# Kernel optimization log

Measured on AMD Instinct MI355X. Metric: run time of the kernel, lower is better.

## Reference

```python
import math
import jax, jax.numpy as jnp
from jax import lax

D_MODEL = 1024
BATCH = 16
SEQ = 2048
DEPTH = 4

HEAD_DIM = 64
N_HEADS = D_MODEL // HEAD_DIM
N_KV_HEADS = 4
GROUP = N_HEADS // N_KV_HEADS
HQ = N_HEADS * HEAD_DIM
HKV = N_KV_HEADS * HEAD_DIM
N_A_LAYERS = DEPTH // 2
N_B_LAYERS = DEPTH - N_A_LAYERS
SWA_WINDOW = 128
Q_BLOCK = 128
N_BRANCH = 3
CMP_LEN = 32
CMP_STRIDE = 16
CMP_HIDDEN = 256
SEL_BLOCK = 64
SEL_TOP = 8
SEL_FORCE_LOCAL = 2
SEL_CHUNK = 32
NSA_WINDOW = 512
NUM_BUCKETS = 32
MAX_DISTANCE = 128
EPS = 1e-6
NEG = -1e30
FORCE_BONUS = 1e6
A_IN = 2 * HQ + 2 * HKV
B_IN = HQ + N_BRANCH * N_HEADS + N_BRANCH * HQ


def rms_norm(x, g):
    xf = x.astype(jnp.float32)
    xf = xf * lax.rsqrt(jnp.mean(xf * xf, axis=-1, keepdims=True) + EPS)
    return (xf * g.astype(jnp.float32)).astype(x.dtype)


def t5_bucket(dist):
    d = jnp.maximum(dist, 0)
    max_exact = NUM_BUCKETS // 2
    large = max_exact + (jnp.log(jnp.maximum(d, 1).astype(jnp.float32) / max_exact)
                         / math.log(MAX_DISTANCE / max_exact)
                         * (NUM_BUCKETS - max_exact)).astype(jnp.int32)
    large = jnp.minimum(large, NUM_BUCKETS - 1)
    return jnp.where(d < max_exact, d, large)


def head_bias(table, dist):
    b = table[t5_bucket(dist)]
    b = jnp.moveaxis(b, -1, 0)
    return b.reshape(N_KV_HEADS, GROUP, *dist.shape)


def banded_attention(q, k, v, window, table, sink):
    B_, S = q.shape[0], q.shape[1]
    nb = S // Q_BLOCK
    n_prev = -(-(window - 1) // Q_BLOCK)
    pad = n_prev * Q_BLOCK
    span = pad + Q_BLOCK
    kp = jnp.pad(k, ((0, 0), (pad, 0), (0, 0), (0, 0)))
    vp = jnp.pad(v, ((0, 0), (pad, 0), (0, 0), (0, 0)))
    scale = HEAD_DIM ** -0.5

    def block(i):
        start = i * Q_BLOCK
        qb = lax.dynamic_slice_in_dim(q, start, Q_BLOCK, axis=1)
        kb = lax.dynamic_slice_in_dim(kp, start, span, axis=1)
        vb = lax.dynamic_slice_in_dim(vp, start, span, axis=1)
        qpos = start + jnp.arange(Q_BLOCK)
        kpos = start - pad + jnp.arange(span)
        dist = qpos[:, None] - kpos[None, :]
        mask = (dist >= 0) & (dist < window) & (kpos[None, :] >= 0)
        logits = jnp.einsum('bqhgd,bkhd->bhgqk', qb, kb,
                            preferred_element_type=jnp.float32) * scale
        logits = jnp.where(mask, logits + head_bias(table, dist), NEG)
        if sink is None:
            p = jax.nn.softmax(logits, axis=-1)
        else:
            s = sink.astype(jnp.float32)[None, :, :, None, None]
            m = jnp.maximum(jnp.max(logits, axis=-1, keepdims=True), s)
            e = jnp.exp(logits - m)
            p = e / (jnp.sum(e, axis=-1, keepdims=True) + jnp.exp(s - m))
        return jnp.einsum('bhgqk,bkhd->bqhgd', p.astype(v.dtype), vb)

    out = lax.map(block, jnp.arange(nb))
    return out.transpose(1, 0, 2, 3, 4, 5).reshape(q.shape)


def swa_layer(x, norm_g, w_in, q_gain, k_gain, sink, w_out, table):
    B_, S, _ = x.shape
    proj = rms_norm(x, norm_g) @ w_in
    q = rms_norm(proj[..., :HQ].reshape(B_, S, N_KV_HEADS, GROUP, HEAD_DIM), q_gain)
    k = rms_norm(proj[..., HQ:HQ + HKV].reshape(B_, S, N_KV_HEADS, HEAD_DIM), k_gain)
    v = proj[..., HQ + HKV:HQ + 2 * HKV].reshape(B_, S, N_KV_HEADS, HEAD_DIM)
    z = proj[..., HQ + 2 * HKV:]
    o = banded_attention(q, k, v, SWA_WINDOW, table, sink.reshape(N_KV_HEADS, GROUP))
    o = o.reshape(B_, S, HQ) * jax.nn.silu(z)
    return x + o @ w_out


def compress(t, pos_emb, w1, w2):
    B_, S = t.shape[0], t.shape[1]
    r = CMP_LEN // CMP_STRIDE
    chunks = t.reshape(B_, S // CMP_STRIDE, CMP_STRIDE, N_KV_HEADS, HEAD_DIM)
    n_cmp = S // CMP_STRIDE - r + 1
    blocks = jnp.concatenate([chunks[:, j:j + n_cmp] for j in range(r)], axis=2)
    blocks = blocks + pos_emb[:, None, :]
    flat = blocks.transpose(0, 1, 3, 2, 4).reshape(B_, n_cmp, N_KV_HEADS, CMP_LEN * HEAD_DIM)
    return jax.nn.silu(flat @ w1) @ w2


def nsa_shared_kv(x, norm_g, w_kv, k_gain, cmp_k_pos, cmp_k_w1, cmp_k_w2,
                  cmp_v_pos, cmp_v_w1, cmp_v_w2):
    B_, S, _ = x.shape
    kv = (rms_norm(x, norm_g) @ w_kv).reshape(B_, S, 2 * N_BRANCH, N_KV_HEADS, HEAD_DIM)
    k_cmp = rms_norm(compress(kv[:, :, 0], cmp_k_pos, cmp_k_w1, cmp_k_w2), k_gain[0])
    v_cmp = compress(kv[:, :, 1], cmp_v_pos, cmp_v_w1, cmp_v_w2)
    k_slc = rms_norm(kv[:, :, 2], k_gain[1])
    v_slc = kv[:, :, 3]
    k_win = rms_norm(kv[:, :, 4], k_gain[2])
    v_win = kv[:, :, 5]
    return k_cmp, v_cmp, k_slc, v_slc, k_win, v_win


def selected_attention(q, k, v, sel_idx, table):
    B_, S = q.shape[0], q.shape[1]
    nsel = S // SEL_BLOCK
    n_top = sel_idx.shape[-1]
    n_keys = n_top * SEL_BLOCK
    kb = k.reshape(B_, nsel, SEL_BLOCK, N_KV_HEADS, HEAD_DIM).transpose(0, 3, 1, 2, 4)
    kb = kb.reshape(B_, N_KV_HEADS, nsel, SEL_BLOCK * HEAD_DIM)
    vb = v.reshape(B_, nsel, SEL_BLOCK, N_KV_HEADS, HEAD_DIM).transpose(0, 3, 1, 2, 4)
    vb = vb.reshape(B_, N_KV_HEADS, nsel, SEL_BLOCK * HEAD_DIM)
    table_t = table.reshape(NUM_BUCKETS, N_KV_HEADS, GROUP).transpose(1, 0, 2)
    head_idx = jnp.arange(N_KV_HEADS)[None, :, None, None]
    offs = jnp.arange(SEL_BLOCK)
    scale = HEAD_DIM ** -0.5

    def chunk(c):
        start = c * SEL_CHUNK
        qc = lax.dynamic_slice_in_dim(q, start, SEL_CHUNK, axis=1)
        ic = lax.dynamic_slice_in_dim(sel_idx, start, SEL_CHUNK, axis=2)
        flat = ic.reshape(B_, N_KV_HEADS, SEL_CHUNK * n_top, 1)
        kg = jnp.take_along_axis(kb, flat, axis=2).reshape(B_, N_KV_HEADS, SEL_CHUNK, n_keys, HEAD_DIM)
        vg = jnp.take_along_axis(vb, flat, axis=2).reshape(B_, N_KV_HEADS, SEL_CHUNK, n_keys, HEAD_DIM)
        kpos = (ic[..., None] * SEL_BLOCK + offs).reshape(B_, N_KV_HEADS, SEL_CHUNK, n_keys)
        dist = (start + jnp.arange(SEL_CHUNK))[None, None, :, None] - kpos
        logits = jnp.einsum('bqhgd,bhqkd->bhgqk', qc, kg,
                            preferred_element_type=jnp.float32) * scale
        bias = jnp.moveaxis(table_t[head_idx, t5_bucket(dist)], -1, 2)
        logits = jnp.where((dist >= 0)[:, :, None], logits + bias, NEG)
        p = jax.nn.softmax(logits, axis=-1)
        return jnp.einsum('bhgqk,bhqkd->bqhgd', p.astype(v.dtype), vg)

    out = lax.map(chunk, jnp.arange(S // SEL_CHUNK))
    return out.transpose(1, 0, 2, 3, 4, 5).reshape(q.shape)


def nsa_layer(x, norm_g, w_in, q_gain, w_out, table, k_cmp, v_cmp, k_slc, v_slc, k_win, v_win):
    B_, S, _ = x.shape
    proj = rms_norm(x, norm_g) @ w_in
    q = rms_norm(proj[..., :HQ].reshape(B_, S, N_KV_HEADS, GROUP, HEAD_DIM), q_gain)
    gate_logits = proj[..., HQ:HQ + N_BRANCH * N_HEADS].reshape(B_, S, N_BRANCH, N_HEADS)
    z = proj[..., HQ + N_BRANCH * N_HEADS:].reshape(B_, S, N_BRANCH, N_HEADS, HEAD_DIM)
    pos = jnp.arange(S)
    scale = HEAD_DIM ** -0.5

    n_cmp = k_cmp.shape[1]
    cmp_start = jnp.arange(n_cmp) * CMP_STRIDE
    dist_c = pos[:, None] - (cmp_start + CMP_LEN - 1)[None, :]
    valid_c = dist_c >= 0
    logits = jnp.einsum('bshgd,bchd->bhgsc', q, k_cmp,
                        preferred_element_type=jnp.float32) * scale
    logits = jnp.where(valid_c, logits + head_bias(table, dist_c), NEG)
    p_cmp = jax.nn.softmax(logits, axis=-1) * valid_c
    o_cmp = jnp.einsum('bhgsc,bchd->bshgd', p_cmp.astype(v_cmp.dtype), v_cmp)

    nsel = S // SEL_BLOCK
    sel_start = jnp.arange(nsel) * SEL_BLOCK
    overlap = ((cmp_start[:, None] < sel_start[None, :] + SEL_BLOCK)
               & (cmp_start[:, None] + CMP_LEN > sel_start[None, :])).astype(jnp.float32)
    imp = jnp.einsum('bhsc,cj->bhsj', p_cmp.sum(axis=2), overlap)
    blk = jnp.arange(nsel)
    causal = sel_start[None, :] <= pos[:, None]
    rel_blk = (pos // SEL_BLOCK)[:, None] - blk[None, :]
    forced = (blk[None, :] == 0) | ((rel_blk >= 0) & (rel_blk < SEL_FORCE_LOCAL))
    score = jnp.where(causal, imp + jnp.where(forced, FORCE_BONUS, 0.0), NEG)
    _, sel_idx = lax.top_k(score, min(SEL_TOP, nsel))
    o_slc = selected_attention(q, k_slc, v_slc, sel_idx, table)

    o_win = banded_attention(q, k_win, v_win, NSA_WINDOW, table, None)

    o_all = jnp.stack([o_cmp, o_slc, o_win], axis=2).reshape(B_, S, N_BRANCH, N_HEADS, HEAD_DIM)
    o = jnp.einsum('bschd,bsch->bshd', o_all * jax.nn.silu(z), jax.nn.sigmoid(gate_logits))
    return x + o.reshape(B_, S, HQ) @ w_out


def setup_inputs(seed: int = 0) -> dict:
    key = jax.random.key(seed)
    ks = jax.random.split(key, 24)
    f32 = jnp.float32
    nrm = lambda k, shape, s: jax.random.normal(k, shape, f32) * s
    return {
        "x": nrm(ks[0], (BATCH, SEQ, D_MODEL), 1.0),
        "rel_table": nrm(ks[1], (NUM_BUCKETS, N_HEADS), 0.5),
        "a_norm": 1.0 + nrm(ks[2], (N_A_LAYERS, D_MODEL), 0.02),
        "a_w_in": nrm(ks[3], (N_A_LAYERS, D_MODEL, A_IN), D_MODEL ** -0.5),
        "a_q_gain": 1.0 + nrm(ks[4], (N_A_LAYERS, HEAD_DIM), 0.02),
        "a_k_gain": 1.0 + nrm(ks[5], (N_A_LAYERS, HEAD_DIM), 0.02),
        "a_sink": nrm(ks[6], (N_A_LAYERS, N_HEADS), 1.0),
# ... rest of the reference not shown
```

## Files before the change

kernel.hip:

```cpp
#include <hip/hip_runtime.h>
#include <hip/hip_cooperative_groups.h>
#include <cstdio>
#include <cstdint>
#include <cstring>
namespace cg = cooperative_groups;
#ifndef PROBE_MODE
#define PROBE_MODE 0
#endif

#define LAS __attribute__((address_space(3)))
typedef unsigned short bf16_t;
typedef short bf16x8 __attribute__((ext_vector_type(8)));
typedef short s16x4 __attribute__((ext_vector_type(4)));
typedef float f32x4 __attribute__((ext_vector_type(4)));
typedef float f32x2 __attribute__((ext_vector_type(2)));
typedef unsigned u32x4 __attribute__((ext_vector_type(4)));
typedef unsigned u32x2 __attribute__((ext_vector_type(2)));
typedef __bf16 bf16x2_t __attribute__((ext_vector_type(2)));
typedef _Float16 h16x2 __attribute__((ext_vector_type(2)));
typedef _Float16 h16x8 __attribute__((ext_vector_type(8)));

constexpr int NTHR = 512;
constexpr int T_ = 32768, S_ = 2048, NB_ = 16, D_ = 1024;
constexpr int A_IN = 2560, B_INP = 4352  , KVW = 1536, KVB_N = KVW + 4096  ;
// ... 164 lines not shown
            for (int i = 0; i < 4; ++i) v[rr][i] = *(const f32x4*)(p.x + (size_t)(r0 + rr) * D_ + i * 256 + lane * 4);
#pragma unroll
        for (int rr = 0; rr < 2; ++rr) {
            bf16_t* xb = (bf16_t*)(p.ws + WS_XB) + (size_t)(r0 + rr) * D_;
            float ss = 0.f;
#pragma unroll
            for (int i = 0; i < 4; ++i) {
                ss += v[rr][i][0] * v[rr][i][0] + v[rr][i][1] * v[rr][i][1] + v[rr][i][2] * v[rr][i][2] + v[rr][i][3] * v[rr][i][3];
                u32x2 w; w[0] = pack2h(v[rr][i][0], v[rr][i][1]); w[1] = pack2h(v[rr][i][2], v[rr][i][3]);
                *(u32x2*)(xb + i * 256 + lane * 4) = w;
            }
#pragma unroll
            for (int o = 32; o >= 1; o >>= 1) ss += __shfl_xor(ss, o);
            if (lane == 0) ((float*)(p.ws + WS_PART))[r0 + rr] = ss;
        }
    }
    for (int i = bid * NTHR + tid; i < 15 * T_ / 4; i += nblk * NTHR) ((f32x4*)(p.ws + WS_PART) + T_ / 4)[i] = (f32x4){0.f, 0.f, 0.f, 0.f};
}

namespace pg8 {
#define PG8_LAS __attribute__((address_space(3)))
constexpr int BM = 256, BK = 64, HALF = 128, HTB = HALF * BK * 2  , STAGE_BYTES = 8 * HTB, NXCD = 8, WGM = 8;
constexpr int PART_OFF = STAGE_BYTES + 256, GAIN_OFF = PART_OFF + 16384;
__host__ __device__ __forceinline__ int lds_byte(int r, int c) { const int st = (r >> 4) * 2 + (c >> 5), rr = r & 15, cc = c & 31, ob = rr * 64 + cc * 2; return st * 1024 + (ob ^ (((ob >> 9) & 1) << 5)); }
__host__ __device__ __forceinline__ void stage_rc(int b, int& R, int& C) { const int st = b / 1024, sb = b % 1024, swz = sb ^ (((sb >> 9) & 1) << 5); R = (st >> 1) * 16 + swz / 64; C = (st & 1) * 32 + (swz % 64) / 2; }
__host__ __device__ __forceinline__ int perm32(int rho) { const int n = rho >> 4, i = rho & 15; return 8 * (i >> 2) + 4 * n + (i & 3); }
struct Unit { int pm, pn; };
struct Gemm { const bf16_t* A; const bf16_t* Bt; int M, N, K; };
struct StaticOrder {
    int nM, nN, nwg, G, c;
    __host__ __device__ void init(int M, int N, int G_, int c_) { nM = M / BM; nN = N / BM; nwg = nM * nN; G = G_; c = c_; }
    __host__ __device__ bool next(int i, Unit& u) const {
        const long L = (long)i * G + c; if (L >= nwg) return false;
        int wgid = (int)L; { const int q = nwg / NXCD, r = nwg % NXCD, xcd = wgid % NXCD, off = wgid / NXCD; wgid = (xcd < r ? xcd * (q + 1) : r * (q + 1) + (xcd - r) * q) + off; }
        const int nig = WGM * nN, gid = wgid / nig, fm = gid * WGM, gsz = (nM - fm) < WGM ? (nM - fm) : WGM;
        u.pm = fm + ((wgid % nig) % gsz); u.pn = (wgid % nig) / gsz; return true;
    }
    __device__ __forceinline__ void a_ready(const Unit&) const {}
    __device__ __forceinline__ void done(const Unit&) const {}
};
struct ALinear { int lda;
    __device__ __forceinline__ size_t base(int pm) const { return (size_t)pm * 256 * lda * 2; }
    __device__ __forceinline__ size_t hstep() const { return (size_t)128 * lda * 2; }
    __device__ __forceinline__ size_t kstep() const { return 128; }
    __device__ __forceinline__ int rowstride() const { return lda; } };
struct ACmp { int colbase;
    __device__ __forceinline__ size_t base(int pm) const { const int bh = 2 * pm; return ((size_t)(bh >> 2) * S_ * KVW + colbase + (bh & 3) * 64) * 2; }
    __device__ __forceinline__ size_t hstep() const { return 128; }
    __device__ __forceinline__ size_t kstep() const { return (size_t)KVW * 2; }
    __device__ __forceinline__ int rowstride() const { return 16 * KVW; } };

template <bool F16> __device__ __forceinline__ f32x4 mma16(bf16x8 b, bf16x8 a, f32x4 c) {
    if constexpr (F16) return __builtin_amdgcn_mfma_f32_16x16x32_f16(__builtin_bit_cast(h16x8, b), __builtin_bit_cast(h16x8, a), c, 0, 0, 0);
    else return __builtin_amdgcn_mfma_f32_16x16x32_bf16(b, a, c, 0, 0, 0);
}
template <class Epi, class Sched, class AFn, bool ALIGN_EPI = false, bool SP2 = false, bool F16 = false>
__device__ __forceinline__ void gemm_phase(PG8_LAS unsigned char* lds, const Gemm g, const Sched& S, const Epi& E, const AFn& AF) {
    const int tid = ::opaque_tid(), wid = __builtin_amdgcn_readfirstlane(tid >> 6), lane = tid & 63, wr = wid >> 2, wc = wid & 3, fr = lane & 15, fq = lane >> 4;
    const int K = g.K, nt = K / BK;
    unsigned voffA[2], voffB[2];
#pragma unroll
    for (int i = 0; i < 2; ++i) { int R, C; stage_rc(tid * 16 + i * 8192, R, C); const int Rb = Epi::PERM ? ((R & ~31) + perm32(R & 31)) : R;
        voffA[i] = (unsigned)(R * AF.rowstride() + C) * 2u; voffB[i] = (unsigned)(Rb * K + C) * 2u; }
    const size_t kstepB = (size_t)(BK * 2), kstepA = AF.kstep();
    const size_t hstepB = (size_t)HALF * K * 2, hstepA = AF.hstep();
    const size_t tstepB = 2 * hstepB;
    const unsigned ldsw = (unsigned)wid * 1024u;
    const int aoff = lds_byte(wr * 64 + fr, fq * 8), boff = lds_byte(wc * 32 + fr, fq * 8);
#define PG8_SA(b, h) (((b) * 2 + (h)) * HTB)
#define PG8_SB(b, h) ((4 + (b) * 2 + (h)) * HTB)
#define PG8_STAGE(bufoff, gbase, voff) do { _Pragma("unroll") for (int _i = 0; _i < 2; ++_i) \
        __builtin_amdgcn_global_load_lds((const unsigned*)((const char*)(gbase) + (voff)[_i]), (PG8_LAS unsigned*)(lds + (bufoff) + ldsw + _i * 8192), 16, 0, 0); } while (0)
#define PG8_LDA(dst, b, h) do { _Pragma("unroll") for (int m = 0; m < 4; ++m) _Pragma("unroll") for (int k = 0; k < 2; ++k) dst[m][k] = *(const PG8_LAS bf16x8*)(lds + PG8_SA(b, h) + aoff + m * 2048 + k * 1024); } while (0)
#define PG8_LDB(dst, b, h) do { _Pragma("unroll") for (int n = 0; n < 2; ++n) _Pragma("unroll") for (int k = 0; k < 2; ++k) dst[n][k] = *(const PG8_LAS bf16x8*)(lds + PG8_SB(b, h) + boff + n * 2048 + k * 1024); } while (0)
#define PG8_MMA(ai, bj, At, Bt) do { __builtin_amdgcn_s_setprio(1); _Pragma("unroll") for (int m = 0; m < 4; ++m) _Pragma("unroll") for (int n = 0; n < 2; ++n) _Pragma("unroll") for (int k = 0; k < 2; ++k) \
        acc[ai][bj][m][n] = mma16<F16>(Bt[n][k], At[m][k], acc[ai][bj][m][n]); __builtin_amdgcn_s_setprio(0); } while (0)
#define PG8_WAIT_V(n) asm volatile("s_waitcnt vmcnt(" #n ")" ::: "memory")
#define PG8_WAIT_L(n) asm volatile("s_waitcnt lgkmcnt(" #n ")" ::: "memory")
#define PG8_BAR __builtin_amdgcn_s_barrier()
#define PG8_SCHED __builtin_amdgcn_sched_barrier(0)
    Unit cur, nxt; int ui = 0;
    if (!S.next(0, cur)) return;
    if constexpr (Epi::LDSAUX) E.fill_gains(lds, tid);
    int pend = 0;
    f32x4 acc[2][2][4][2];
#pragma unroll
    for (int a = 0; a < 2; ++a)
#pragma unroll
        for (int b = 0; b < 2; ++b)
#pragma unroll
            for (int m = 0; m < 4; ++m)
#pragma unroll
                for (int n = 0; n < 2; ++n) acc[a][b][m][n] = (f32x4){0.f, 0.f, 0.f, 0.f};
    bf16x8 At[4][2], B0[2][2], B1[2][2];
    const char* cA = (const char*)g.A + AF.base(cur.pm); const char* cB = (const char*)g.Bt + (size_t)cur.pn * tstepB;
    S.a_ready(cur);
    if constexpr (SP2) {
// ... 69 lines not shown
#pragma unroll
                    for (int n = 0; n < 2; ++n) acc[a][b][m][n] = (f32x4){0.f, 0.f, 0.f, 0.f};
        cur = nxt; cA = nA; cB = nB; ++ui;
        if constexpr (ALIGN_EPI) { if (wr == 1) PG8_BAR; }
    }
    PG8_WAIT_V(0);
    if constexpr (!ALIGN_EPI) { if (wr == 0) PG8_BAR; }
    PG8_BAR;
    if constexpr (Epi::AFTER_DRAIN) { E.fused(acc, cur, wr, wc, fr, fq, lds, wid, lane); S.done(cur); }
#undef PG8_SA
#undef PG8_SB
#undef PG8_STAGE
#undef PG8_LDA
#undef PG8_LDB
#undef PG8_MMA
#undef PG8_WAIT_V
#undef PG8_WAIT_L
#undef PG8_BAR
#undef PG8_SCHED
}

}

enum { M_PLAIN = 0, M_NORM = 1, M_SIGM = 2, M_SKIP = 3, M_SILUB = 4, M_NORMZ = 5  , M_PLAINZ = 6, M_NORMQ = 7   };
struct GroupInfo { int mode; bf16_t* dst; int ld; const float* aux; float* fdst; int auxidx; };

template <class GroupFn>
struct EpiProj {
    static constexpr bool PERM = false, AFTER_DRAIN = false, LDSAUX = GroupFn::LDSAUX;
    const float* part;
    GroupFn gf;
    __device__ __forceinline__ void fill_gains(PG8_LAS unsigned char* lds, int tid) const {
        if (tid < 256) { const float* gp = gf.gainp(tid >> 6); if (gp) ((PG8_LAS float*)(lds + pg8::GAIN_OFF))[tid] = gp[tid & 63]; }
    }
    template <int MODE>
    __device__ __forceinline__ void body(const f32x4 (&acc)[2][2][4][2], const pg8::Unit& u, int wr, int fr, int fq, const GroupInfo& gi, PG8_LAS unsigned char* lds) const {
        { const int tt = ::opaque_tid(); fr = tt & 15; fq = (tt >> 4) & 3; }
        constexpr bool NRM = (MODE == M_NORM || MODE == M_NORMZ || MODE == M_NORMQ);
        constexpr bool ZR = (MODE == M_NORMZ || MODE == M_PLAINZ);
        f32x4 aux[2][2];
        if (NRM || MODE == M_SILUB) {
            if (LDSAUX) {
                const unsigned ga = (unsigned)(uintptr_t)(lds + pg8::GAIN_OFF) + gi.auxidx * 256 + fq * 32;
                asm volatile("ds_read_b128 %0, %4\n\tds_read_b128 %1, %4 offset:16\n\tds_read_b128 %2, %4 offset:128\n\tds_read_b128 %3, %4 offset:144\n\ts_waitcnt lgkmcnt(0)"
                             : "=&v"(aux[0][0]), "=&v"(aux[0][1]), "=&v"(aux[1][0]), "=&v"(aux[1][1]) : "v"(ga) : "memory");
            } else {
            int fqo = fq; asm volatile("" : "+v"(fqo));
// ... 22 lines not shown
#pragma unroll
                for (int m = 0; m < 4; ++m) rs[m] = __shfl(rl, m * 16 + fr);
            }
#pragma unroll
            for (int m = 0; m < 4; ++m) {
                const int row = u.pm * 256 + ai * 128 + wr * 64 + m * 16 + fr;
                f32x4 v[2][2];
#pragma unroll
                for (int bj = 0; bj < 2; ++bj)
#pragma unroll
                    for (int n = 0; n < 2; ++n) v[bj][n] = acc[ai][bj][m][n] * rs[m];
                if (NRM) {
                    float ss = 0.f;
#pragma unroll
                    for (int bj = 0; bj < 2; ++bj)
#pragma unroll
                        for (int n = 0; n < 2; ++n) ss += (v[bj][n][0] * v[bj][n][0] + v[bj][n][1] * v[bj][n][1]) + (v[bj][n][2] * v[bj][n][2] + v[bj][n][3] * v[bj][n][3]);
                    ss += __shfl_xor(ss, 16); ss += __shfl_xor(ss, 32);
                    const float inv = rsqrtf(ss * (1.0f / 64.0f) + EPS) * (MODE == M_NORMQ ? C1 : 1.0f);
#pragma unroll
                    for (int bj = 0; bj < 2; ++bj)
#pragma unroll
                        for (int n = 0; n < 2; ++n) v[bj][n] = v[bj][n] * inv * aux[bj][n];
                } else if (MODE == M_SILUB) {
#pragma unroll
                    for (int bj = 0; bj < 2; ++bj)
#pragma unroll
                        for (int n = 0; n < 2; ++n) {
#pragma unroll
                            for (int r = 0; r < 4; ++r) v[bj][n][r] = silu_f(v[bj][n][r] + aux[bj][n][r]); }
                }
                if (ZR) {
                    if ((row & 127) == 127) {
#pragma unroll
                        for (int bj = 0; bj < 2; ++bj)
#pragma unroll
                            for (int n = 0; n < 2; ++n) v[bj][n] = (f32x4){0.f, 0.f, 0.f, 0.f};
                    }
                }
                if (MODE == M_SIGM) {
#pragma unroll
                    for (int bj = 0; bj < 2; ++bj) {
                        if (32 * bj + 8 * fq < 48) {
#pragma unroll
                            for (int n = 0; n < 2; ++n) { f32x4 sg;
#pragma unroll
                                for (int r = 0; r < 4; ++r) sg[r] = sigmoid_f(v[bj][n][r]);
                                *(f32x4*)(gi.fdst + (size_t)row * 48 + 32 * bj + 8 * fq + 4 * n) = sg; }
                        }
                    }
                } else {
                    u32x4 w[2];
#pragma unroll
                    for (int bj = 0; bj < 2; ++bj) { w[bj][0] = pack2(v[bj][0][0], v[bj][0][1]); w[bj][1] = pack2(v[bj][0][2], v[bj][0][3]); w[bj][2] = pack2(v[bj][1][0], v[bj][1][1]); w[bj][3] = pack2(v[bj][1][2], v[bj][1][3]); }
                    u32x4 wa, wb;
#pragma unroll
                    for (int e = 0; e < 4; ++e) {
                        const unsigned give = odd ? w[0][e] : w[1][e];
                        const unsigned recv = (unsigned)__builtin_amdgcn_mov_dpp((int)give, 0xB1, 0xF, 0xF, true);
                        wa[e] = odd ? recv : w[0][e];
                        wb[e] = odd ? w[1][e] : recv;
                    }
                    bf16_t* const rp = rowp0 + (size_t)((ai * 8 + m) * 16) * gi.ld;
                    *(u32x4*)rp = wa;
                    *(u32x4*)(rp + gi.ld) = wb;
                }
            }
        }
    }
    __device__ __forceinline__ int operator()(const f32x4 (&acc)[2][2][4][2], const pg8::Unit& u, int wr, int wc, int fr, int fq, PG8_LAS unsigned char* lds) const {
        const GroupInfo gi = gf(u.pn * 4 + wc);
        constexpr unsigned MM = GroupFn::MODES;
        if ((MM >> M_PLAIN & 1) && gi.mode == M_PLAIN) { body<M_PLAIN>(acc, u, wr, fr, fq, gi, lds); return LDSAUX ? 16 : 0; }
        else if ((MM >> M_NORM & 1) && gi.mode == M_NORM) { body<M_NORM>(acc, u, wr, fr, fq, gi, lds); return LDSAUX ? 16 : 0; }
        else if ((MM >> M_NORMQ & 1) && gi.mode == M_NORMQ) { body<M_NORMQ>(acc, u, wr, fr, fq, gi, lds); return LDSAUX ? 16 : 0; }
        else if ((MM >> M_SIGM & 1) && gi.mode == M_SIGM) body<M_SIGM>(acc, u, wr, fr, fq, gi, lds);
        else if ((MM >> M_SILUB & 1) && gi.mode == M_SILUB) body<M_SILUB>(acc, u, wr, fr, fq, gi, lds);
        else if ((MM >> M_NORMZ & 1) && gi.mode == M_NORMZ) body<M_NORMZ>(acc, u, wr, fr, fq, gi, lds);
        else if ((MM >> M_PLAINZ & 1) && gi.mode == M_PLAINZ) body<M_PLAINZ>(acc, u, wr, fr, fq, gi, lds);
        return 0;
    }
};

template <bool LAST>
struct EpiOut {
    static constexpr bool PERM = false, AFTER_DRAIN = false, LDSAUX = false;
    bf16_t* xh; float* out; float* part;
    static __device__ __forceinline__ unsigned nb(unsigned v) { return (unsigned)__builtin_amdgcn_mov_dpp((int)v, 0xB1, 0xF, 0xF, true); }
    __device__ __forceinline__ int operator()(const f32x4 (&acc)[2][2][4][2], const pg8::Unit& u, int wr, int wc, int fr, int fq, PG8_LAS unsigned char*) const {
        { const int tt = ::opaque_tid(); fr = tt & 15; fq = (tt >> 4) & 3; }
        const bool odd = fr & 1;
        const size_t lane0 = (size_t)(u.pm * 256 + wr * 64 + (fr & ~1)) * D_ + u.pn * 256 + 64 * wc;
        bf16_t* const xp = xh + lane0 + 8 * fq + (odd ? 32 : 0);
#pragma unroll
        for (int ai = 0; ai < 2; ++ai) {
            u32x4 xa[4], xb[4];
            float ssel = 0.f;
#pragma unroll
// ... 25 lines not shown
                } else {
                    u32x4 w[2];
#pragma unroll
                    for (int bj = 0; bj < 2; ++bj) {
                        w[bj][0] = pack2h(x0[bj][0], x0[bj][1]); w[bj][1] = pack2h(x0[bj][2], x0[bj][3]); w[bj][2] = pack2h(x1[bj][0], x1[bj][1]); w[bj][3] = pack2h(x1[bj][2], x1[bj][3]);
                        ss += ((x0[bj][0] * x0[bj][0] + x0[bj][1] * x0[bj][1]) + (x0[bj][2] * x0[bj][2] + x0[bj][3] * x0[bj][3])) + ((x1[bj][0] * x1[bj][0] + x1[bj][1] * x1[bj][1]) + (x1[bj][2] * x1[bj][2] + x1[bj][3] * x1[bj][3]));
                    }
                    u32x4 wa, wb;
#pragma unroll
                    for (int e = 0; e < 4; ++e) { const unsigned recv = nb(odd ? w[0][e] : w[1][e]); wa[e] = odd ? recv : w[0][e]; wb[e] = odd ? w[1][e] : recv; }
                    *(u32x4*)(xp + (size_t)(ai * 128 + m * 16) * D_) = wa; *(u32x4*)(xp + (size_t)(ai * 128 + m * 16 + 1) * D_) = wb;
                    ss += __shfl_xor(ss, 16); ss += __shfl_xor(ss, 32);
                    if (fq == m) ssel = ss;
                }
            }
            if (!LAST) part[(size_t)(u.pn * 4 + wc) * T_ + u.pm * 256 + ai * 128 + wr * 64 + fq * 16 + fr] = ssel;
            asm volatile("" ::: "memory");
        }
        return 0;
    }
};

struct GfA {
    static constexpr unsigned MODES = 1u << M_PLAIN | 1u << M_NORM | 1u << M_NORMQ;
    static constexpr bool LDSAUX = true;
    bf16_t* proj; const float* qg; const float* kg;
    __device__ __forceinline__ const float* gainp(int j) const { return j == 0 ? qg : (j == 1 ? kg : nullptr); }
    __device__ __forceinline__ GroupInfo operator()(int G) const {
        GroupInfo gi; gi.dst = proj + G * 64; gi.ld = A_IN; gi.fdst = nullptr; gi.aux = nullptr; gi.mode = M_PLAIN; gi.auxidx = 0;
        if (G < 16) { gi.mode = M_NORMQ; gi.aux = qg; } else if (G < 20) { gi.mode = M_NORM; gi.aux = kg; gi.auxidx = 1; }
        return gi;
    }
};
struct GfB {
    static constexpr unsigned MODES = 1u << M_PLAIN | 1u << M_NORM | 1u << M_NORMQ | 1u << M_SIGM;
    static constexpr bool LDSAUX = true;
    __device__ __forceinline__ const float* gainp(int j) const { return j == 0 ? qg : (j == 1 ? kvg + 64 : (j == 2 ? kvg + 128 : nullptr)); }
    int kvgroups; bf16_t* kv; const float* kvg; bf16_t* q; bf16_t* z; float* gates; const float* qg;
    __device__ __forceinline__ GroupInfo operator()(int G) const {
        GroupInfo gi; gi.fdst = nullptr; gi.aux = nullptr; gi.mode = M_PLAIN; gi.dst = nullptr; gi.ld = 0; gi.auxidx = 0;
        if (G < kvgroups) {
            gi.dst = kv + G * 64; gi.ld = KVW;
            const int s = G >> 2;
            if (s == 2) { gi.mode = M_NORM; gi.aux = kvg + 64; gi.auxidx = 1; } else if (s == 4) { gi.mode = M_NORM; gi.aux = kvg + 128; gi.auxidx = 2; }
            return gi;
        }
        const int Gp = G - kvgroups;
        if (Gp < 16) { gi.mode = M_NORMQ; gi.aux = qg; gi.dst = q + Gp * 64; gi.ld = D_; }
        else if (Gp < 64) { gi.dst = z + (Gp - 16) * 64; gi.ld = 3072; }
        else if (Gp == 64) { gi.mode = M_SIGM; gi.fdst = gates; }
        else gi.mode = M_SKIP;
        return gi;
    }
};
struct GfG {
    static constexpr unsigned MODES = 1u << M_SIGM;
    static constexpr bool LDSAUX = true;
    __device__ __forceinline__ const float* gainp(int) const { return nullptr; }
    float* gates;
    __device__ __forceinline__ GroupInfo operator()(int G) const { GroupInfo gi; gi.dst = nullptr; gi.ld = 0; gi.aux = nullptr; gi.fdst = gates; gi.auxidx = 0; gi.mode = (G == 0) ? M_SIGM : M_SKIP; return gi; }
};
struct GfC1 {
    static constexpr unsigned MODES = 1u << M_SILUB;
    static constexpr bool LDSAUX = false;
    bf16_t* hid; const float* cb;
    __device__ __forceinline__ GroupInfo operator()(int G) const { GroupInfo gi; gi.mode = M_SILUB; gi.dst = hid + G * 64; gi.ld = 256; gi.aux = cb + G * 64; gi.fdst = nullptr; gi.auxidx = 0; return gi; }
};
template <int ISK> struct GfC2 {
    static constexpr unsigned MODES = ISK ? 1u << M_NORMZ : 1u << M_PLAINZ;
    static constexpr bool LDSAUX = false;
    bf16_t* dst; const float* gain;
    __device__ __forceinline__ GroupInfo operator()(int G) const { GroupInfo gi; gi.dst = dst; gi.ld = 64; gi.aux = gain; gi.fdst = nullptr; gi.auxidx = 0;
// ... 20 lines not shown
__device__ __forceinline__ bf16x8 read_kfrag(LAS const char* Kb, int rowbase, int kk, int l15, int g) {
    return *(LAS const bf16x8*)(Kb + (rowbase + l15) * 128 + (((kk * 4 + g) ^ (l15 >> 1)) << 4));
}
__device__ __forceinline__ bf16x8 read_vfrag(LAS const char* Vb, int rowbase, int dt, int l15, int g) {
    const int p = l15 & 3;
    const int sw = ((2 * dt + (p >> 1)) ^ (((2 * g + (l15 >> 3)) & 3) << 1)) << 4;
    const int r0 = rowbase + 4 * g + (l15 >> 2);
    LAS const char* a0 = Vb + r0 * 128 + sw + (p & 1) * 8;
    const s16x4 lo = __builtin_bit_cast(s16x4, __builtin_amdgcn_ds_read_tr16_b64_v4i16((LAS s16x4*)a0));
    const s16x4 hi = __builtin_bit_cast(s16x4, __builtin_amdgcn_ds_read_tr16_b64_v4i16((LAS s16x4*)(a0 + 16 * 128)));
    return (bf16x8){lo[0], lo[1], lo[2], lo[3], hi[0], hi[1], hi[2], hi[3]};
}

template <bool NEAR, bool WMASK, bool LOFF>
__device__ __forceinline__ void attend32(LAS const char* Kb, LAS const char* Vb, int rowbase, const bf16x8 (&qf)[4][2], f32x4 (&o)[4][4],
                                         f32x4 (&l)[4], LAS const float* lutp, int dist0, float laneoff, const f32x4& lsplat, int l15, int g) {
    const bf16x8 ones = __builtin_bit_cast(bf16x8, (u32x4){0x3F803F80u, 0x3F803F80u, 0x3F803F80u, 0x3F803F80u});
    bf16x8 kf[2][2];
#pragma unroll
    for (int kt = 0; kt < 2; ++kt)
#pragma unroll
        for (int kk = 0; kk < 2; ++kk) kf[kt][kk] = read_kfrag(Kb, rowbase + 16 * kt, kk, l15, g);
    bf16x8 pf[4];
#pragma unroll
    for (int h = 0; h < 4; ++h) {
        f32x4 sh[2];
#pragma unroll
        for (int kt = 0; kt < 2; ++kt) {
            f32x4 ci;
            if (NEAR) { ci = (f32x4){lutp[h * LUTW + 16 * kt + 0], lutp[h * LUTW + 16 * kt + 1], lutp[h * LUTW + 16 * kt + 2], lutp[h * LUTW + 16 * kt + 3]};
                        if (LOFF) ci = ci + laneoff; }
            else { if (LOFF) ci = lsplat; else ci = (f32x4){0.f, 0.f, 0.f, 0.f}; }
            sh[kt] = mfma16(kf[kt][0], qf[h][0], ci);
            sh[kt] = mfma16(kf[kt][1], qf[h][1], sh[kt]);
        }
        float t[2][4];
#pragma unroll
        for (int kt = 0; kt < 2; ++kt)
#pragma unroll
            for (int r = 0; r < 4; ++r) {
                float tv = sh[kt][r];
                if (WMASK) { const int d = dist0 - 16 * kt - r; tv = (d >= 512) ? NEGBIG : tv; }
                t[kt][r] = fast_exp2(tv);
            }
        u32x4 pw; pw[0] = pack2(t[0][0], t[0][1]); pw[1] = pack2(t[0][2], t[0][3]); pw[2] = pack2(t[1][0], t[1][1]); pw[3] = pack2(t[1][2], t[1][3]);
        pf[h] = __builtin_bit_cast(bf16x8, pw);
        l[h] = mfma16(ones, pf[h], l[h]);
    }
#pragma unroll
    for (int dt = 0; dt < 4; ++dt) {
        const bf16x8 vf = read_vfrag(Vb, rowbase, dt, l15, g);
#pragma unroll
        for (int h = 0; h < 4; ++h) o[h][dt] = mfma16(vf, pf[h], o[h][dt]);
    }
}

__device__ __forceinline__ void load_qfrags(bf16x8 (&qf)[4][2], const bf16_t* qrow  , int g) {
#pragma unroll
    for (int h = 0; h < 4; ++h)
#pragma unroll
        for (int kk = 0; kk < 2; ++kk) qf[h][kk] = *(const bf16x8*)(qrow + h * 64 + kk * 32 + 8 * g);
#pragma unroll
    for (int h = 0; h < 4; ++h)
#pragma unroll
        for (int kk = 0; kk < 2; ++kk) asm volatile("" : "+v"(qf[h][kk]));
}

__device__ __forceinline__ void build_lut(int tid, LAS char* lds, const float* lutg, int kvh, int variant) {
    const float* src = lutg + (size_t)(variant * 4 + kvh) * (4 * LUTW) + tid;
    LAS float* dst = (LAS float*)(lds + LDS_LUT) + tid;
    dst[0] = src[0]; dst[512] = src[512];
    if (tid < 4 * LUTW - 1024) dst[1024] = src[1024];
}

struct RowT { u32x4 v[2]; };
__device__ __forceinline__ RowT rowt_load(const bf16_t* base  , size_t ld, int lane) {
    RowT r; const int rr = lane >> 3, cc = lane & 7;
    r.v[0] = *(const u32x4*)(base + (size_t)rr * ld + cc * 8); r.v[1] = *(const u32x4*)(base + (size_t)(rr + 8) * ld + cc * 8);
    return r;
}
__device__ __forceinline__ void rowt_store(bf16_t* base, size_t ld, int lane, const RowT& r) {
    const int rr = lane >> 3, cc = lane & 7;
    *(u32x4*)(base + (size_t)rr * ld + cc * 8) = r.v[0]; *(u32x4*)(base + (size_t)(rr + 8) * ld + cc * 8) = r.v[1];
}
__device__ __forceinline__ void rowt_to_lds(LAS char* stg, int lane, const RowT& r) {
    const int rr = lane >> 3, cc = lane & 7;
    *(LAS u32x4*)(stg + rr * 144 + cc * 16) = r.v[0]; *(LAS u32x4*)(stg + (rr + 8) * 144 + cc * 16) = r.v[1];
}
__device__ __forceinline__ RowT rowt_from_lds(LAS const char* stg, int lane) {
    RowT r; const int rr = lane >> 3, cc = lane & 7;
    r.v[0] = *(LAS const u32x4*)(stg + rr * 144 + cc * 16); r.v[1] = *(LAS const u32x4*)(stg + (rr + 8) * 144 + cc * 16);
    return r;
}
template <bool HASPREV>
__device__ __forceinline__ RowT gate_head(LAS char* stg, const f32x4 (&o)[4], float gs, const RowT& z, const RowT& prev, int lane, int l15, int g) {
    u32x2 zz[4], pv[4];
    rowt_to_lds(stg, lane, z);
#pragma unroll
    for (int dt = 0; dt < 4; ++dt) zz[dt] = *(LAS const u32x2*)(stg + l15 * 144 + 32 * dt + 8 * g);
    if (HASPREV) {
        rowt_to_lds(stg, lane, prev);
#pragma unroll
        for (int dt = 0; dt < 4; ++dt) pv[dt] = *(LAS const u32x2*)(stg + l15 * 144 + 32 * dt + 8 * g);
    }
#pragma unroll
    for (int dt = 0; dt < 4; ++dt) {
        float v0 = o[dt][0] * gs * silu_f(bflo(zz[dt][0])), v1 = o[dt][1] * gs * silu_f(bfhi(zz[dt][0]));
        float v2 = o[dt][2] * gs * silu_f(bflo(zz[dt][1])), v3 = o[dt][3] * gs * silu_f(bfhi(zz[dt][1]));
        if (HASPREV) { v0 += bflo(pv[dt][0]); v1 += bfhi(pv[dt][0]); v2 += bflo(pv[dt][1]); v3 += bfhi(pv[dt][1]); }
        u32x2 wv; wv[0] = pack2(v0, v1); wv[1] = pack2(v2, v3);
        *(LAS u32x2*)(stg + l15 * 144 + 32 * dt + 8 * g) = wv;
    }
    return rowt_from_lds(stg, lane);
}
__device__ __forceinline__ void gate_branch4(LAS char* stg, bf16_t* ow  , size_t old_, const f32x4 (&o)[4][4], const f32x4 (&l)[4], const float* gbr  ,
                                             const bf16_t* zw  , int lane, int l15, int g) {
    RowT zq[4], pq[4]; float gv[4];
#pragma unroll
    for (int h = 0; h < 4; ++h) { gv[h] = gbr[h]; zq[h] = rowt_load(zw + h * 64, 3072, lane); pq[h] = rowt_load(ow + h * 64, old_, lane); }
#pragma unroll
    for (int h = 0; h < 4; ++h) {
        const float lt = l[h][0];
        const RowT r = gate_head<true>(stg, o[h], gv[h] / lt, zq[h], pq[h], lane, l15, g);
        rowt_store(ow + h * 64, old_, lane, r);
    }
}

__device__ __forceinline__ int attn_item(int rnd, int bid, int nblk) {
    if (rnd * nblk >= 1024) return -1;
    int it;
    if (nblk == 256) {
        const unsigned tab = (bid >> 6) == 0 ? 0x04CFu   : (bid >> 6) == 1 ? 0x13DEu   : (bid >> 6) == 2 ? 0x27ABu   : 0x5689u  ;
        const int Jt = (int)((tab >> (4 * rnd)) & 15u);
        it = (15 - Jt) * 64 + (bid & 63); }
    else it = rnd * nblk + ((rnd & 1) ? (nblk - 1 - bid) : bid);
    return it < 1024 ? it : -1;
// ... 238 lines not shown
                        LAS char* nb = lds + LDS_TB + (t0 & 3) * 16384;
                        const bf16_t* kn = TILE_SRC(t0);
                        dma_rows(tid, nb, kn, KVW, 64, false);
                        dma_rows(tid, nb + 8192, kn + 256, KVW, 64, true);
                    }
                }
            }
            if (st == n_slc) {
                gate_branch4(stg, owave, old_, o, l, grow + 16, zwave + 1024, lane, l15, g);
#pragma unroll
                for (int h = 0; h < 4; ++h) {
                    l[h] = (f32x4){0.f, 0.f, 0.f, 0.f};
#pragma unroll
                    for (int dt = 0; dt < 4; ++dt) o[h][dt] = (f32x4){0.f, 0.f, 0.f, 0.f};
                }
            }
            const int dist0 = dj * 64 + qi - 4 * g;
            const float loff = (br == 0) ? (((selbits >> jk) & 1u) ? 0.f : NEGBIG) : 0.f;
            const f32x4 lsplat = (f32x4){loff, loff, loff, loff};
            LAS const float* lutp = lut + (255 - dist0);
            LAS const char* kb = lds + LDS_TB + (st & (NRB - 1)) * 16384;
            if (dj >= 0 && (br == 0 || dj <= 8) && pmode != 1) {
                const int sub_lo = (br == 1 && dj == 8 && (w & 3) >= 2) ? 1 : 0, sub_hi = (dj == 0 && (w & 3) < 2) ? 1 : (pmode == 2 ? 4 : 2);
#pragma unroll 1
                for (int sub = sub_lo; sub < sub_hi; ++sub) {
                    LAS const char* Kb = kb + (sub & 1) * 4096; LAS const char* Vb = kb + 8192 + (sub & 1) * 4096;
                    if (dj <= 2) attend32<true, false, true>(Kb, Vb, 0, qf, o, l, lutp + 32 * (sub & 1), dist0 - 32 * (sub & 1), loff, lsplat, l15, g);
                    else if (br == 1 && dj == 8) attend32<false, true, false>(Kb, Vb, 0, qf, o, l, lut, dist0 - 32 * (sub & 1), loff, lsplat, l15, g);
                    else attend32<false, false, true>(Kb, Vb, 0, qf, o, l, lut, dist0 - 32 * (sub & 1), loff, lsplat, l15, g);
                }
            }
        }
        asm volatile("s_waitcnt lgkmcnt(0)" ::: "memory"); __builtin_amdgcn_s_barrier(); asm volatile("" ::: "memory");
        { const int itn = attn_item(rnd + 1, bid, nblk); if (itn >= 0) attn_b_issue(tid, lds, p.ws, itn); }
        gate_branch4(stg, owave, old_, o, l, grow + 32, zwave + 2048, lane, l15, g);
    }
}

#undef TGO_
#undef zwave
#undef owave
#undef TILE_SRC
#undef zrow
#undef grow
#undef orow
#undef qrow
#undef Q
// ... 207 lines not shown
```

Before: 2.263 ms.

## Fuse SiLU into GEMM epilogue, reswizzle GEMM LDS, restructure attention inner loops

Applies SiLU to the z projection inside the GEMM epilogue through a new M_SILU mode. The attention gate then multiplies by z directly instead of staging z and prev through LDS and recomputing SiLU per element. It also replaces the GEMM LDS swizzle with an XOR-by-row 16-byte chunk layout, which is meant to cut bank conflicts on fragment reads. Output stores become nontemporal. In the attention kernel, V fragments are hoisted ahead of the per-head loop and the common two-sub-block case is unrolled explicitly. The costs are more live registers and rounding z to bf16 after SiLU rather than before it.

```diff
diff --git a/kernel.hip b/kernel.hip
--- a/kernel.hip
+++ b/kernel.hip
@@ -210,8 +210,8 @@
 #define PG8_LAS __attribute__((address_space(3)))
 constexpr int BM = 256, BK = 64, HALF = 128, HTB = HALF * BK * 2  , STAGE_BYTES = 8 * HTB, NXCD = 8, WGM = 8;
 constexpr int PART_OFF = STAGE_BYTES + 256, GAIN_OFF = PART_OFF + 16384;
-__host__ __device__ __forceinline__ int lds_byte(int r, int c) { const int st = (r >> 4) * 2 + (c >> 5), rr = r & 15, cc = c & 31, ob = rr * 64 + cc * 2; return st * 1024 + (ob ^ (((ob >> 9) & 1) << 5)); }
-__host__ __device__ __forceinline__ void stage_rc(int b, int& R, int& C) { const int st = b / 1024, sb = b % 1024, swz = sb ^ (((sb >> 9) & 1) << 5); R = (st >> 1) * 16 + swz / 64; C = (st & 1) * 32 + (swz % 64) / 2; }
+__host__ __device__ __forceinline__ int lds_byte(int r, int c) { const int rr = r & 7; return (r >> 3) * 1024 + rr * 128 + ((((c >> 3) ^ rr) & 7) << 4) + (c & 7) * 2; }
+__host__ __device__ __forceinline__ void stage_rc(int b, int& R, int& C) { const int st = b / 1024, sb = b % 1024, rr = sb >> 7, pch = (sb >> 4) & 7; R = st * 8 + rr; C = (pch ^ rr) << 3; }
 __host__ __device__ __forceinline__ int perm32(int rho) { const int n = rho >> 4, i = rho & 15; return 8 * (i >> 2) + 4 * n + (i & 3); }
 struct Unit { int pm, pn; };
 struct Gemm { const bf16_t* A; const bf16_t* Bt; int M, N, K; };
@@ -254,13 +254,13 @@
     const size_t hstepB = (size_t)HALF * K * 2, hstepA = AF.hstep();
     const size_t tstepB = 2 * hstepB;
     const unsigned ldsw = (unsigned)wid * 1024u;
-    const int aoff = lds_byte(wr * 64 + fr, fq * 8), boff = lds_byte(wc * 32 + fr, fq * 8);
+    const int aoff[2] = {lds_byte(wr * 64 + fr, fq * 8), lds_byte(wr * 64 + fr, fq * 8 + 32)}, boff[2] = {lds_byte(wc * 32 + fr, fq * 8), lds_byte(wc * 32 + fr, fq * 8 + 32)};
 #define PG8_SA(b, h) (((b) * 2 + (h)) * HTB)
 #define PG8_SB(b, h) ((4 + (b) * 2 + (h)) * HTB)
 #define PG8_STAGE(bufoff, gbase, voff) do { _Pragma("unroll") for (int _i = 0; _i < 2; ++_i) \
         __builtin_amdgcn_global_load_lds((const unsigned*)((const char*)(gbase) + (voff)[_i]), (PG8_LAS unsigned*)(lds + (bufoff) + ldsw + _i * 8192), 16, 0, 0); } while (0)
-#define PG8_LDA(dst, b, h) do { _Pragma("unroll") for (int m = 0; m < 4; ++m) _Pragma("unroll") for (int k = 0; k < 2; ++k) dst[m][k] = *(const PG8_LAS bf16x8*)(lds + PG8_SA(b, h) + aoff + m * 2048 + k * 1024); } while (0)
-#define PG8_LDB(dst, b, h) do { _Pragma("unroll") for (int n = 0; n < 2; ++n) _Pragma("unroll") for (int k = 0; k < 2; ++k) dst[n][k] = *(const PG8_LAS bf16x8*)(lds + PG8_SB(b, h) + boff + n * 2048 + k * 1024); } while (0)
+#define PG8_LDA(dst, b, h) do { _Pragma("unroll") for (int m = 0; m < 4; ++m) _Pragma("unroll") for (int k = 0; k < 2; ++k) dst[m][k] = *(const PG8_LAS bf16x8*)(lds + PG8_SA(b, h) + aoff[k] + m * 2048); } while (0)
+#define PG8_LDB(dst, b, h) do { _Pragma("unroll") for (int n = 0; n < 2; ++n) _Pragma("unroll") for (int k = 0; k < 2; ++k) dst[n][k] = *(const PG8_LAS bf16x8*)(lds + PG8_SB(b, h) + boff[k] + n * 2048); } while (0)
 #define PG8_MMA(ai, bj, At, Bt) do { __builtin_amdgcn_s_setprio(1); _Pragma("unroll") for (int m = 0; m < 4; ++m) _Pragma("unroll") for (int n = 0; n < 2; ++n) _Pragma("unroll") for (int k = 0; k < 2; ++k) \
         acc[ai][bj][m][n] = mma16<F16>(Bt[n][k], At[m][k], acc[ai][bj][m][n]); __builtin_amdgcn_s_setprio(0); } while (0)
 #define PG8_WAIT_V(n) asm volatile("s_waitcnt vmcnt(" #n ")" ::: "memory")
@@ -376,7 +376,7 @@
 
 }
 
-enum { M_PLAIN = 0, M_NORM = 1, M_SIGM = 2, M_SKIP = 3, M_SILUB = 4, M_NORMZ = 5  , M_PLAINZ = 6, M_NORMQ = 7   };
+enum { M_PLAIN = 0, M_NORM = 1, M_SIGM = 2, M_SKIP = 3, M_SILUB = 4, M_NORMZ = 5  , M_PLAINZ = 6, M_NORMQ = 7  , M_SILU = 8   };
 struct GroupInfo { int mode; bf16_t* dst; int ld; const float* aux; float* fdst; int auxidx; };
 
 template <class GroupFn>
@@ -445,6 +445,13 @@
                     for (int bj = 0; bj < 2; ++bj)
 #pragma unroll
                         for (int n = 0; n < 2; ++n) v[bj][n] = v[bj][n] * inv * aux[bj][n];
+                } else if (MODE == M_SILU) {
+#pragma unroll
+                    for (int bj = 0; bj < 2; ++bj)
+#pragma unroll
+                        for (int n = 0; n < 2; ++n) {
+#pragma unroll
+                            for (int r = 0; r < 4; ++r) v[bj][n][r] = silu_f(v[bj][n][r]); }
                 } else if (MODE == M_SILUB) {
 #pragma unroll
                     for (int bj = 0; bj < 2; ++bj)
@@ -485,8 +492,8 @@
                         wb[e] = odd ? w[1][e] : recv;
                     }
                     bf16_t* const rp = rowp0 + (size_t)((ai * 8 + m) * 16) * gi.ld;
-                    *(u32x4*)rp = wa;
-                    *(u32x4*)(rp + gi.ld) = wb;
+                    __builtin_nontemporal_store(wa, (u32x4*)rp);
+                    __builtin_nontemporal_store(wb, (u32x4*)(rp + gi.ld));
                 }
             }
         }
@@ -497,6 +504,7 @@
         if ((MM >> M_PLAIN & 1) && gi.mode == M_PLAIN) { body<M_PLAIN>(acc, u, wr, fr, fq, gi, lds); return LDSAUX ? 16 : 0; }
         else if ((MM >> M_NORM & 1) && gi.mode == M_NORM) { body<M_NORM>(acc, u, wr, fr, fq, gi, lds); return LDSAUX ? 16 : 0; }
         else if ((MM >> M_NORMQ & 1) && gi.mode == M_NORMQ) { body<M_NORMQ>(acc, u, wr, fr, fq, gi, lds); return LDSAUX ? 16 : 0; }
+        else if ((MM >> M_SILU & 1) && gi.mode == M_SILU) { body<M_SILU>(acc, u, wr, fr, fq, gi, lds); return LDSAUX ? 16 : 0; }
         else if ((MM >> M_SIGM & 1) && gi.mode == M_SIGM) body<M_SIGM>(acc, u, wr, fr, fq, gi, lds);
         else if ((MM >> M_SILUB & 1) && gi.mode == M_SILUB) body<M_SILUB>(acc, u, wr, fr, fq, gi, lds);
         else if ((MM >> M_NORMZ & 1) && gi.mode == M_NORMZ) body<M_NORMZ>(acc, u, wr, fr, fq, gi, lds);
@@ -568,18 +576,18 @@
 };
 
 struct GfA {
-    static constexpr unsigned MODES = 1u << M_PLAIN | 1u << M_NORM | 1u << M_NORMQ;
+    static constexpr unsigned MODES = 1u << M_PLAIN | 1u << M_NORM | 1u << M_NORMQ | 1u << M_SILU;
     static constexpr bool LDSAUX = true;
     bf16_t* proj; const float* qg; const float* kg;
     __device__ __forceinline__ const float* gainp(int j) const { return j == 0 ? qg : (j == 1 ? kg : nullptr); }
     __device__ __forceinline__ GroupInfo operator()(int G) const {
         GroupInfo gi; gi.dst = proj + G * 64; gi.ld = A_IN; gi.fdst = nullptr; gi.aux = nullptr; gi.mode = M_PLAIN; gi.auxidx = 0;
-        if (G < 16) { gi.mode = M_NORMQ; gi.aux = qg; } else if (G < 20) { gi.mode = M_NORM; gi.aux = kg; gi.auxidx = 1; }
+        if (G < 16) { gi.mode = M_NORMQ; gi.aux = qg; } else if (G < 20) { gi.mode = M_NORM; gi.aux = kg; gi.auxidx = 1; } else if (G >= 24) gi.mode = M_SILU;
         return gi;
     }
 };
 struct GfB {
-    static constexpr unsigned MODES = 1u << M_PLAIN | 1u << M_NORM | 1u << M_NORMQ | 1u << M_SIGM;
+    static constexpr unsigned MODES = 1u << M_PLAIN | 1u << M_NORM | 1u << M_NORMQ | 1u << M_SIGM | 1u << M_SILU;
     static constexpr bool LDSAUX = true;
     __device__ __forceinline__ const float* gainp(int j) const { return j == 0 ? qg : (j == 1 ? kvg + 64 : (j == 2 ? kvg + 128 : nullptr)); }
     int kvgroups; bf16_t* kv; const float* kvg; bf16_t* q; bf16_t* z; float* gates; const float* qg;
@@ -593,7 +601,7 @@
         }
         const int Gp = G - kvgroups;
         if (Gp < 16) { gi.mode = M_NORMQ; gi.aux = qg; gi.dst = q + Gp * 64; gi.ld = D_; }
-        else if (Gp < 64) { gi.dst = z + (Gp - 16) * 64; gi.ld = 3072; }
+        else if (Gp < 64) { gi.mode = M_SILU; gi.dst = z + (Gp - 16) * 64; gi.ld = 3072; }
         else if (Gp == 64) { gi.mode = M_SIGM; gi.fdst = gates; }
         else gi.mode = M_SKIP;
         return gi;
@@ -660,6 +668,9 @@
 #pragma unroll
         for (int kk = 0; kk < 2; ++kk) kf[kt][kk] = read_kfrag(Kb, rowbase + 16 * kt, kk, l15, g);
     bf16x8 pf[4];
+    bf16x8 vf[4];
+#pragma unroll
+    for (int dt = 0; dt < 4; ++dt) vf[dt] = read_vfrag(Vb, rowbase, dt, l15, g);
 #pragma unroll
     for (int h = 0; h < 4; ++h) {
         f32x4 sh[2];
@@ -684,12 +695,8 @@
         u32x4 pw; pw[0] = pack2(t[0][0], t[0][1]); pw[1] = pack2(t[0][2], t[0][3]); pw[2] = pack2(t[1][0], t[1][1]); pw[3] = pack2(t[1][2], t[1][3]);
         pf[h] = __builtin_bit_cast(bf16x8, pw);
         l[h] = mfma16(ones, pf[h], l[h]);
-    }
-#pragma unroll
-    for (int dt = 0; dt < 4; ++dt) {
-        const bf16x8 vf = read_vfrag(Vb, rowbase, dt, l15, g);
-#pragma unroll
-        for (int h = 0; h < 4; ++h) o[h][dt] = mfma16(vf, pf[h], o[h][dt]);
+#pragma unroll
+        for (int dt = 0; dt < 4; ++dt) o[h][dt] = mfma16(vf[dt], pf[h], o[h][dt]);
     }
 }
 
@@ -732,24 +739,22 @@
 }
 template <bool HASPREV>
 __device__ __forceinline__ RowT gate_head(LAS char* stg, const f32x4 (&o)[4], float gs, const RowT& z, const RowT& prev, int lane, int l15, int g) {
-    u32x2 zz[4], pv[4];
-    rowt_to_lds(stg, lane, z);
-#pragma unroll
-    for (int dt = 0; dt < 4; ++dt) zz[dt] = *(LAS const u32x2*)(stg + l15 * 144 + 32 * dt + 8 * g);
-    if (HASPREV) {
-        rowt_to_lds(stg, lane, prev);
-#pragma unroll
-        for (int dt = 0; dt < 4; ++dt) pv[dt] = *(LAS const u32x2*)(stg + l15 * 144 + 32 * dt + 8 * g);
-    }
 #pragma unroll
     for (int dt = 0; dt < 4; ++dt) {
-        float v0 = o[dt][0] * gs * silu_f(bflo(zz[dt][0])), v1 = o[dt][1] * gs * silu_f(bfhi(zz[dt][0]));
-        float v2 = o[dt][2] * gs * silu_f(bflo(zz[dt][1])), v3 = o[dt][3] * gs * silu_f(bfhi(zz[dt][1]));
-        if (HASPREV) { v0 += bflo(pv[dt][0]); v1 += bfhi(pv[dt][0]); v2 += bflo(pv[dt][1]); v3 += bfhi(pv[dt][1]); }
-        u32x2 wv; wv[0] = pack2(v0, v1); wv[1] = pack2(v2, v3);
+        u32x2 wv; wv[0] = pack2(o[dt][0] * gs, o[dt][1] * gs); wv[1] = pack2(o[dt][2] * gs, o[dt][3] * gs);
         *(LAS u32x2*)(stg + l15 * 144 + 32 * dt + 8 * g) = wv;
     }
-    return rowt_from_lds(stg, lane);
+    const RowT orow = rowt_from_lds(stg, lane);
+    RowT r;
+#pragma unroll
+    for (int i = 0; i < 2; ++i)
+#pragma unroll
+        for (int e = 0; e < 4; ++e) {
+            float lo = bflo(orow.v[i][e]) * bflo(z.v[i][e]), hi = bfhi(orow.v[i][e]) * bfhi(z.v[i][e]);
+            if (HASPREV) { lo += bflo(prev.v[i][e]); hi += bfhi(prev.v[i][e]); }
+            r.v[i][e] = pack2(lo, hi);
+        }
+    return r;
 }
 __device__ __forceinline__ void gate_branch4(LAS char* stg, bf16_t* ow  , size_t old_, const f32x4 (&o)[4][4], const f32x4 (&l)[4], const float* gbr  ,
                                              const bf16_t* zw  , int lane, int l15, int g) {
@@ -1034,7 +1039,11 @@
             LAS const char* kb = lds + LDS_TB + (st & (NRB - 1)) * 16384;
             if (dj >= 0 && (br == 0 || dj <= 8) && pmode != 1) {
                 const int sub_lo = (br == 1 && dj == 8 && (w & 3) >= 2) ? 1 : 0, sub_hi = (dj == 0 && (w & 3) < 2) ? 1 : (pmode == 2 ? 4 : 2);
-#pragma unroll 1
+                if (dj > 2 && !(br == 1 && dj == 8)) {
+                    attend32<false, false, true>(kb, kb + 8192, 0, qf, o, l, lut, dist0, loff, lsplat, l15, g);
+                    attend32<false, false, true>(kb + 4096, kb + 8192 + 4096, 0, qf, o, l, lut, dist0 - 32, loff, lsplat, l15, g);
+                } else
+#pragma unroll
                 for (int sub = sub_lo; sub < sub_hi; ++sub) {
                     LAS const char* Kb = kb + (sub & 1) * 4096; LAS const char* Vb = kb + 8192 + (sub & 1) * 4096;
                     if (dj <= 2) attend32<true, false, true>(Kb, Vb, 0, qf, o, l, lutp + 32 * (sub & 1), dist0 - 32 * (sub & 1), loff, lsplat, l15, g);
```

New measurement: 2.195 ms. 1.03x faster.
